# Performance work log

Measured on AMD Instinct MI355X. Metric: run time of the kernel, lower is better.

## Reference

```python
import math
import jax, jax.numpy as jnp
from jax import lax

D_MODEL = 1024
BATCH = 8
SEQ = 2048
DEPTH = 4

GRID_W = 64
CTX_LEN = 256
EPS = 1e-6
D_RNN = 1024
LRU_BLOCKS = 16
LRU_BW = D_RNN // LRU_BLOCKS
CONV_W = 4
CONV_LEFT = 2
LRU_C = 8.0
ATTN_HEADS = 8
ATTN_DH = D_MODEL // (2 * ATTN_HEADS)
D_QK = ATTN_HEADS * 2 * ATTN_DH
D_V = ATTN_HEADS * 2 * ATTN_DH
Q_BLOCK = 128
ROPE_THETA = 10000.0
ROPE_FREQS = ATTN_DH // 4
PEER_HEADS = 8
N_KEYS = 128
N_EXPERTS = N_KEYS * N_KEYS
PEER_DQ = 128
PEER_TOPK = 16
PEER_CHUNK = 32
D_IN = 2 * D_RNN + 2 * D_QK + D_V + 2 * D_MODEL
SPLIT_AT = (D_RNN, 2 * D_RNN, 2 * D_RNN + D_QK, 2 * D_RNN + 2 * D_QK,
            2 * D_RNN + 2 * D_QK + D_V, 2 * D_RNN + 2 * D_QK + D_V + D_MODEL)


def rmsnorm(x, g):
    xf = x.astype(jnp.float32)
    y = xf * lax.rsqrt(jnp.mean(xf * xf, axis=-1, keepdims=True) + EPS)
    return (y * g.astype(jnp.float32)).astype(x.dtype)


def modulate(h, shift, scale):
    return h * (1.0 + scale) + shift


def dwconv_centred(x, w, b):
    L = x.shape[1]
    xp = jnp.pad(x, ((0, 0), (CONV_LEFT, CONV_W - 1 - CONV_LEFT), (0, 0)))
    y = b
    for k in range(CONV_W):
        y = y + xp[:, k:k + L] * w[k]
    return y


def block_diag_linear(x, w, b):
    B, L, _ = x.shape
    xb = x.reshape(B, L, LRU_BLOCKS, LRU_BW)
    return jnp.einsum('blni,nij->blnj', xb, w).reshape(B, L, D_RNN) + b


def rglru_scan(u, w, b, lam, h0, reverse):
    uf = u.astype(jnp.float32)
    rec = jax.nn.sigmoid(block_diag_linear(u, w[0], b[0]).astype(jnp.float32))
    inp = jax.nn.sigmoid(block_diag_linear(u, w[1], b[1]).astype(jnp.float32))
    log_a = -LRU_C * rec * jax.nn.softplus(-lam.astype(jnp.float32))
    a = jnp.exp(log_a)
    drive = jnp.sqrt(-jnp.expm1(2.0 * log_a)) * (inp * uf)
    edge = -1 if reverse else 0
    drive = drive.at[:, edge].add(a[:, edge] * h0)

    def combine(earlier, later):
        return (earlier[0] * later[0], later[0] * earlier[1] + later[1])

    _, h = lax.associative_scan(combine, (a, drive), reverse=reverse, axis=1)
    return h, (h[:, 0] if reverse else h[:, -1])


def axial_rope_tables(n_tokens):
    rows = n_tokens // GRID_W
    row, col = jnp.meshgrid(jnp.arange(rows), jnp.arange(GRID_W), indexing='ij')
    pos = jnp.stack([row.reshape(-1), col.reshape(-1)], axis=-1).astype(jnp.float32)
    inv = ROPE_THETA ** (-jnp.arange(ROPE_FREQS, dtype=jnp.float32) / ROPE_FREQS)
    ang = pos[:, :, None] * inv
    return jnp.cos(ang), jnp.sin(ang)


def apply_rope(x, cos, sin):
    B, L, H, M, _ = x.shape
    xr = x.astype(jnp.float32).reshape(B, L, H, M, 2, 2, ROPE_FREQS)
    x1, x2 = xr[..., 0, :], xr[..., 1, :]
    c = cos[None, :, None, None]
    s = sin[None, :, None, None]
    out = jnp.stack([x1 * c - x2 * s, x2 * c + x1 * s], axis=-2)
    return out.reshape(x.shape).astype(x.dtype)


def diff_attend(q, k, v, lam):
    B, Lq = q.shape[:2]
    nb = Lq // Q_BLOCK
    qb = q.reshape(B, nb, Q_BLOCK, ATTN_HEADS, 2, ATTN_DH).swapaxes(0, 1)
    vf = v.astype(jnp.float32)

    def one_block(qi):
        s = jnp.einsum('bqhmd,bkhmd->bhmqk', qi, k, preferred_element_type=jnp.float32)
        p = jax.nn.softmax(s, axis=-1)
        w = p[:, :, 0] - lam * p[:, :, 1]
        return jnp.einsum('bhqk,bkhe->bqhe', w, vf)

    o = lax.map(one_block, qb)
    return o.swapaxes(0, 1).reshape(B, Lq, ATTN_HEADS, 2 * ATTN_DH)


def mixer(hx, hc, w_in, conv_w, conv_b, lru_w, lru_b, lru_lam, diff_lam, subln_g,
          w_br_lru, w_br_attn, w_out, lambda_init, cos, sin, update_ctx):
    B, L, _ = hx.shape
    C = hc.shape[1]
    dt = hx.dtype
    ul, gl, ql, kl, vl, gal, gbl = jnp.split(hx @ w_in, SPLIT_AT, axis=-1)
    uc, gc, qc, kc, vc, gac, gbc = jnp.split(hc @ w_in, SPLIT_AT, axis=-1)

    uc = dwconv_centred(uc, conv_w, conv_b)
    ul = dwconv_centred(ul, conv_w, conv_b)
    h0 = jnp.zeros((B, D_RNN), jnp.float32)
    hsum_c = jnp.zeros((B, C, D_RNN), jnp.float32)
    hsum_l = jnp.zeros((B, L, D_RNN), jnp.float32)
    for d, rev in enumerate((False, True)):
        h_c, state_c = rglru_scan(uc, lru_w[d], lru_b[d], lru_lam[d], h0, rev)
        h_l, _ = rglru_scan(ul, lru_w[d], lru_b[d], lru_lam[d], state_c, rev)
        hsum_c = hsum_c + h_c
        hsum_l = hsum_l + h_l

    def lru_branch(hsum, gate):
        return (hsum * jax.nn.gelu(gate.astype(jnp.float32))).astype(dt) @ w_br_lru

    lp = diff_lam.astype(jnp.float32)
    lam = jnp.exp(jnp.sum(lp[0] * lp[1])) - jnp.exp(jnp.sum(lp[2] * lp[3])) + lambda_init
    scale = ATTN_DH ** -0.5
    ql = apply_rope(ql.reshape(B, L, ATTN_HEADS, 2, ATTN_DH), cos, sin) * scale
    kl = apply_rope(kl.reshape(B, L, ATTN_HEADS, 2, ATTN_DH), cos, sin)
    qc = qc.reshape(B, C, ATTN_HEADS, 2, ATTN_DH) * scale
    kc = kc.reshape(B, C, ATTN_HEADS, 2, ATTN_DH)
    vl = vl.reshape(B, L, ATTN_HEADS, 2 * ATTN_DH)
    vc = vc.reshape(B, C, ATTN_HEADS, 2 * ATTN_DH)

    def attn_branch(q, k, v):
        o = rmsnorm(diff_attend(q, k, v, lam), subln_g) * (1.0 - lambda_init)
        return o.reshape(q.shape[0], q.shape[1], D_V).astype(dt) @ w_br_attn

    ya_l = attn_branch(ql, jnp.concatenate([kc, kl], axis=1), jnp.concatenate([vc, vl], axis=1))
    out_l = (jax.nn.sigmoid(gal) * lru_branch(hsum_l, gl) + jax.nn.sigmoid(gbl) * ya_l) @ w_out
    out_c = None
    if update_ctx:
        ya_c = attn_branch(qc, kc, vc)
        out_c = (jax.nn.sigmoid(gac) * lru_branch(hsum_c, gc) + jax.nn.sigmoid(gbc) * ya_c) @ w_out
    return out_l, out_c


def peer_ffn(h, wq, keys, u_tab, v_tab):
    B, L, D = h.shape
    q = (h @ wq).reshape(B, L, PEER_HEADS, 2, PEER_DQ // 2).astype(jnp.float32)
    s = jnp.einsum('blhpd,hpnd->blhpn', q, keys.astype(jnp.float32))
    v_top, i_top = lax.top_k(s, PEER_TOPK)
    cand = v_top[..., 0, :, None] + v_top[..., 1, None, :]
    best, pos = lax.top_k(cand.reshape(B, L, PEER_HEADS, PEER_TOPK * PEER_TOPK), PEER_TOPK)
    i1 = jnp.take_along_axis(i_top[..., 0, :], pos // PEER_TOPK, axis=-1)
    i2 = jnp.take_along_axis(i_top[..., 1, :], pos % PEER_TOPK, axis=-1)
    idx = i1 * N_KEYS + i2
    g = jax.nn.softmax(best, axis=-1)
    nc = L // PEER_CHUNK

    def chunk(a):
        return a.reshape((B, nc, PEER_CHUNK) + a.shape[2:]).swapaxes(0, 1)

    def body(args):
        hc, ic, gc = args
        act = jax.nn.gelu(jnp.einsum('btd,bthkd->bthk', hc, u_tab[ic]).astype(jnp.float32))
        return jnp.einsum('bthk,bthkd->btd', (act * gc).astype(h.dtype), v_tab[ic])

    y = lax.map(body, (chunk(h), chunk(idx), chunk(g)))
    return y.swapaxes(0, 1).reshape(B, L, D)


def setup_inputs(seed: int = 0) -> dict:
    key = jax.random.key(seed)
    ks = jax.random.split(key, 24)

    def nrm(k, shape, s):
        return jax.random.normal(k, shape, jnp.float32) * s

    D = D_MODEL
    u = jax.random.uniform(ks[13], (DEPTH, 2, D_RNN), jnp.float32, minval=0.9, maxval=0.999)
    a = u ** (1.0 / LRU_C)
    return {
        'x': nrm(ks[0], (BATCH, SEQ, D), 1.0),
        'c': nrm(ks[1], (BATCH, D), 1.0),
        'ctx': nrm(ks[2], (BATCH, CTX_LEN, D), 1.0),
        'c_ctx': nrm(ks[3], (D,), 1.0),
        'mod_w': nrm(ks[4], (DEPTH, D, 6 * D), 0.5 * D ** -0.5),
        'mod_b': nrm(ks[5], (DEPTH, 6 * D), 0.01),
        'norm1_g': 1.0 + nrm(ks[6], (DEPTH, D), 0.01),
        'norm2_g': 1.0 + nrm(ks[7], (DEPTH, D), 0.01),
        'w_in': nrm(ks[8], (DEPTH, D, D_IN), D ** -0.5),
        'conv_w': nrm(ks[9], (DEPTH, CONV_W, D_RNN), CONV_W ** -0.5),
        'conv_b': nrm(ks[10], (DEPTH, D_RNN), 0.01),
        'lru_w': nrm(ks[11], (DEPTH, 2, 2, LRU_BLOCKS, LRU_BW, LRU_BW), LRU_BW ** -0.5),
        'lru_b': nrm(ks[12], (DEPTH, 2, 2, D_RNN), 0.01),
        'lru_lam': jnp.log(a) - jnp.log1p(-a),
        'diff_lam': nrm(ks[14], (DEPTH, 4, ATTN_DH), 0.1),
        'subln_g': 1.0 + nrm(ks[15], (DEPTH, 2 * ATTN_DH), 0.01),
        'w_br_lru': nrm(ks[16], (DEPTH, D_RNN, D), D_RNN ** -0.5),
        'w_br_attn': nrm(ks[17], (DEPTH, D_V, D), D_V ** -0.5),
        'w_out': nrm(ks[18], (DEPTH, D, D), D ** -0.5),
        'peer_wq': nrm(ks[19], (DEPTH, D, PEER_HEADS * PEER_DQ), D ** -0.5),
        'peer_keys': nrm(ks[20], (DEPTH, PEER_HEADS, 2, N_KEYS, PEER_DQ // 2), (PEER_DQ // 2) ** -0.5),
        'peer_u': nrm(ks[21], (DEPTH, N_EXPERTS, D), D ** -0.5),
        'peer_v': nrm(ks[22], (DEPTH, N_EXPERTS, D), PEER_HEADS ** -0.5),
        'final_g': 1.0 + nrm(ks[23], (D,), 0.01),
    }


def reference(x, c, ctx, c_ctx, mod_w, mod_b, norm1_g, norm2_g, w_in, conv_w, conv_b,
              lru_w, lru_b, lru_lam, diff_lam, subln_g, w_br_lru, w_br_attn, w_out,
              peer_wq, peer_keys, peer_u, peer_v, final_g):
    L = x.shape[1]
    cos, sin = axial_rope_tables(L)
    s_lat = jax.nn.silu(c)
    s_ctx = jax.nn.silu(c_ctx)
    for li in range(DEPTH):
        update_ctx = li < DEPTH - 1
        lambda_init = 0.8 - 0.6 * math.exp(-0.3 * li)
        m_l = jnp.split((s_lat @ mod_w[li] + mod_b[li])[:, None, :], 6, axis=-1)
        m_c = jnp.split(s_ctx @ mod_w[li] + mod_b[li], 6, axis=-1)
        hx = modulate(rmsnorm(x, norm1_g[li]), m_l[0], m_l[1])
        hc = modulate(rmsnorm(ctx, norm1_g[li]), m_c[0], m_c[1])
        out_l, out_c = mixer(hx, hc, w_in[li], conv_w[li], conv_b[li], lru_w[li], lru_b[li],
                             lru_lam[li], diff_lam[li], subln_g[li], w_br_lru[li], w_br_attn[li],
                             w_out[li], lambda_init, cos, sin, update_ctx)
        x = x + m_l[2] * out_l
        x = x + m_l[5] * peer_ffn(modulate(rmsnorm(x, norm2_g[li]), m_l[3], m_l[4]),
                                  peer_wq[li], peer_keys[li], peer_u[li], peer_v[li])
        if update_ctx:
            ctx = ctx + m_c[2] * out_c
            ctx = ctx + m_c[5] * peer_ffn(modulate(rmsnorm(ctx, norm2_g[li]), m_c[3], m_c[4]),
                                          peer_wq[li], peer_keys[li], peer_u[li], peer_v[li])
    return rmsnorm(x, final_g)
```

## Files before the change

### kernel.hip

```cpp
#include <hip/hip_runtime.h>
#include <cstdio>
#include <cstdint>

#ifndef PROBE_CAT
#define PROBE_CAT 0
#endif
#ifndef PROBE_N
#define PROBE_N 1
#endif
#define PEER_DBG_SIMPLE_REDUCE 0
#define PEER_DBG_NAIVE_EPI 0
#ifndef OPT_LRU
#define OPT_LRU 1
#endif
constexpr int D = 1024, NBATCH = 8, SEQ = 2048, CTXL = 256, DEPTH = 4;
constexpr int ML = NBATCH * SEQ, MC = NBATCH * CTXL, MT = ML + MC;
constexpr int DIN = 7168;
constexpr int C_U = 0, C_GL = 1024, C_Q = 2048, C_K = 3072, C_V = 4096, C_GA = 5120, C_GB = 6144;
constexpr float EPS = 1e-6f;
constexpr int NTHREADS = 512, NWAVES = 8;

typedef unsigned short bf16_t;
__device__ __forceinline__ float bf2f(bf16_t v) { return __uint_as_float(((unsigned)v) << 16); }
__device__ __forceinline__ unsigned pk2(float lo, float hi) { unsigned r; asm("v_cvt_pk_bf16_f32 %0, %1, %2" : "=v"(r) : "v"(lo), "v"(hi)); return r; }
// ... 390 lines not shown
    return __uint_as_float(rr[0]) + __uint_as_float(rr[1]);
}

__device__ __forceinline__ void ph_norm(const P& p, int bid, int nb, const float* g, int li, int sh_i, int sc_i, int Mrows, bf16_t* out, bool from_inputs) {
    const int lane = otid() & 63, wave = otid() >> 6; const float* X = (const float*)(p.ws + WS_X); const float* MOD = (const float*)(p.ws + WS_MOD);
    for (int row = bid * 8 + wave; row < Mrows; row += nb * 8) {
        const float4* xr = (const float4*)(from_inputs ? (row < ML ? p.x + (size_t)row * D : p.ctx + (size_t)(row - ML) * D) : X + (size_t)row * D); float4 v[4]; float ss = 0;
#pragma unroll
        for (int j = 0; j < 4; ++j) { v[j] = xr[64 * j + lane]; ss += v[j].x * v[j].x + v[j].y * v[j].y + v[j].z * v[j].z + v[j].w * v[j].w; }
        const float rs = rsqrtf(wave_sum(ss) * (1.f / D) + EPS);
        const float* mrow = MOD + ((size_t)li * 9 + row_mod_idx(row)) * 6144;
#pragma unroll
        for (int j = 0; j < 4; ++j) { const int c0 = (64 * j + lane) * 4; const float4 gg = *(const float4*)(g + c0), sh = *(const float4*)(mrow + sh_i * 1024 + c0), sc = *(const float4*)(mrow + sc_i * 1024 + c0);
            ushort4 o; o.x = f2bf(v[j].x * rs * gg.x * (1.f + sc.x) + sh.x); o.y = f2bf(v[j].y * rs * gg.y * (1.f + sc.y) + sh.y); o.z = f2bf(v[j].z * rs * gg.z * (1.f + sc.z) + sh.z); o.w = f2bf(v[j].w * rs * gg.w * (1.f + sc.w) + sh.w);
            *(ushort4*)(out + (size_t)row * D + c0) = o; }
    }
}
namespace att {
using bf16x8 = __attribute__((ext_vector_type(8))) short;
using s16x4  = __attribute__((ext_vector_type(4))) short;
using f32x16 = __attribute__((ext_vector_type(16))) float;
using u32x4  = __attribute__((ext_vector_type(4))) unsigned;
constexpr int QBLK = 32, KVBLK = 64;
constexpr float SCALE = 0.125f, THR = 8.f;
constexpr int SHM_V = KVBLK * 128 * 2, SHM_K = KVBLK * 64 * 2;
constexpr int OFF_V = 0, OFF_K = 2 * SHM_V, OFF_WS = OFF_K + 2 * SHM_K, OFF_OST = OFF_WS + 8 * 64 * 4, LDS_TOTAL = OFF_OST + 8 * 8192;
#define AT_KSWZ(row, colB) ((row) * 128 + ((colB) ^ ((((row) >> 1) & 7) << 4)))
#define AT_SBAR() __builtin_amdgcn_sched_barrier(0)
__device__ __forceinline__ int crow(int r, int hi) { return (r & 3) + 8 * (r >> 2) + 4 * hi; }
__device__ __forceinline__ unsigned cvtpk(float lo, float hi) { unsigned r; asm volatile("v_cvt_pk_bf16_f32 %0, %1, %2" : "=v"(r) : "v"(lo), "v"(hi)); return r; }

__device__ __forceinline__ void partialSM(f32x16& p0, f32x16& p1, float& m_reg, float& mn, float& alpha) {
  constexpr float C = SCALE * 1.4426950408889634f;
  float pmax = p0[0];
#pragma unroll
  for (int r = 1; r < 16; ++r) pmax = fmaxf(pmax, p0[r]);
#pragma unroll
  for (int r = 0; r < 16; ++r) pmax = fmaxf(pmax, p1[r]);
  { auto rr = __builtin_amdgcn_permlane32_swap(__float_as_uint(pmax), __float_as_uint(pmax), false, false);
    pmax = fmaxf(__uint_as_float(rr[0]), __uint_as_float(rr[1])); }
  if (__builtin_expect(__all(pmax - m_reg <= THR / SCALE), 1)) { mn = m_reg; alpha = 1.f; }
  else { mn = fmaxf(m_reg, pmax); alpha = __builtin_amdgcn_exp2f((m_reg - mn) * C); m_reg = mn; }
  const float mnC = -mn * C;
#pragma unroll
  for (int r = 0; r < 16; ++r) p0[r] = fmaf(p0[r], C, mnC);
#pragma unroll
  for (int r = 0; r < 16; ++r) p1[r] = fmaf(p1[r], C, mnC);
#pragma unroll
  for (int r = 0; r < 16; ++r) p0[r] = __builtin_amdgcn_exp2f(p0[r]);
}
__device__ __forceinline__ void finishSM(f32x16& p0, f32x16& p1, float alpha, float& l_reg, bf16x8& pa0, bf16x8& pa1, bf16x8& pa2, bf16x8& pa3) {
#pragma unroll
  for (int r = 0; r < 16; ++r) p1[r] = __builtin_amdgcn_exp2f(p1[r]);
  float ps = 0;
#pragma unroll
  for (int r = 0; r < 16; ++r) ps += p0[r];
#pragma unroll
  for (int r = 0; r < 16; ++r) ps += p1[r];
  { auto rr = __builtin_amdgcn_permlane32_swap(__float_as_uint(ps), __float_as_uint(ps), false, false);
    ps = __uint_as_float(rr[0]) + __uint_as_float(rr[1]); }
  l_reg = l_reg * alpha + ps;
#define AT_PK4(P, BASE, OUT) do { unsigned a0 = cvtpk(P[BASE + 0], P[BASE + 1]), a1 = cvtpk(P[BASE + 2], P[BASE + 3]);   \
    unsigned b0 = cvtpk(P[BASE + 4], P[BASE + 5]), b1 = cvtpk(P[BASE + 6], P[BASE + 7]);                              \
    auto r0 = __builtin_amdgcn_permlane32_swap(a0, b0, false, false); auto r1 = __builtin_amdgcn_permlane32_swap(a1, b1, false, false); \
    u32x4 w = {r0[0], r1[0], r0[1], r1[1]}; OUT = *reinterpret_cast<bf16x8*>(&w); } while (0)
  AT_PK4(p0, 0, pa0); AT_PK4(p0, 8, pa1); AT_PK4(p1, 0, pa2); AT_PK4(p1, 8, pa3);
#undef AT_PK4
}
__device__ __forceinline__ void qkt(f32x16& p0, f32x16& p1, const char* Ks, const bf16x8* qr, int r32, int hi) {
  p0 = f32x16{}; p1 = f32x16{};
#pragma unroll
  for (int d0 = 0; d0 < 4; ++d0) { const int cb = (d0 * 16 + hi * 8) * 2;
    const bf16x8 b0 = *reinterpret_cast<const bf16x8*>(Ks + AT_KSWZ(r32, cb));
    const bf16x8 b1 = *reinterpret_cast<const bf16x8*>(Ks + AT_KSWZ(32 + r32, cb));
    p0 = __builtin_amdgcn_mfma_f32_32x32x16_bf16(b0, qr[d0], p0, 0, 0, 0);
    p1 = __builtin_amdgcn_mfma_f32_32x32x16_bf16(b1, qr[d0], p1, 0, 0, 0); }
}
__device__ __forceinline__ int v_st(int k, int c) { const int kk = (k & ~0xC) | ((k & 4) << 1) | ((k & 8) >> 1); return ((kk >> 3) * 4 + (c >> 5)) * 512 + ((kk & 7) * 32 + (c & 31)) * 2; }
__device__ __forceinline__ int v_rd_base(int lane) { return ((lane & 3) << 3) | (((lane >> 2) & 3) << 6) | (((lane >> 4) & 1) << 5) | (((lane >> 5) & 1) << 8); }
constexpr int v_rd_off(int d0, int ks, int half) { return d0 * 512 + ks * 4096 + half * 2048; }
template <int OFF> __device__ __forceinline__ s16x4 tr_read(int vb) {
  s16x4 r; asm volatile("ds_read_b64_tr_b16 %0, %1 offset:%2" : "=&v"(r) : "v"(vb), "i"(OFF) : "memory"); return r;
}
template <int D0> __device__ __forceinline__ void pv_one(f32x16& od, int vb, bf16x8 pa0, bf16x8 pa1, bf16x8 pa2, bf16x8 pa3) {
  const s16x4 l0 = tr_read<v_rd_off(D0, 0, 0)>(vb), h0 = tr_read<v_rd_off(D0, 0, 1)>(vb), l1 = tr_read<v_rd_off(D0, 1, 0)>(vb), h1 = tr_read<v_rd_off(D0, 1, 1)>(vb);
  const s16x4 l2 = tr_read<v_rd_off(D0, 2, 0)>(vb), h2 = tr_read<v_rd_off(D0, 2, 1)>(vb), l3 = tr_read<v_rd_off(D0, 3, 0)>(vb), h3 = tr_read<v_rd_off(D0, 3, 1)>(vb);
  asm volatile("s_waitcnt lgkmcnt(0)" ::: "memory"); AT_SBAR();
#define AT_PK(L, H) (bf16x8){L[0], L[1], L[2], L[3], H[0], H[1], H[2], H[3]}
  od = __builtin_amdgcn_mfma_f32_32x32x16_bf16(pa0, AT_PK(l0, h0), od, 0, 0, 0);
  od = __builtin_amdgcn_mfma_f32_32x32x16_bf16(pa1, AT_PK(l1, h1), od, 0, 0, 0);
  od = __builtin_amdgcn_mfma_f32_32x32x16_bf16(pa2, AT_PK(l2, h2), od, 0, 0, 0);
  od = __builtin_amdgcn_mfma_f32_32x32x16_bf16(pa3, AT_PK(l3, h3), od, 0, 0, 0);
#undef AT_PK
}
__device__ __forceinline__ void pv_d0(f32x16* o, int vb, bf16x8 pa0, bf16x8 pa1, bf16x8 pa2, bf16x8 pa3) {
  pv_one<0>(o[0], vb, pa0, pa1, pa2, pa3); pv_one<1>(o[1], vb, pa0, pa1, pa2, pa3); pv_one<2>(o[2], vb, pa0, pa1, pa2, pa3); pv_one<3>(o[3], vb, pa0, pa1, pa2, pa3);
}

__device__ __forceinline__ void attn_unit(const bf16_t* __restrict__ PROJ, bf16_t* __restrict__ ATT, float* stash, int h, int qrow0, int NT, int ctx0, int lat0, bool is_ctx,
                                          float lam, float osc, const float* __restrict__ sg, char* lds) {
  const int tid = otid(), wid = tid >> 6, lane = tid & 63, r32 = lane & 31, hi = lane >> 5;
  char* V_lds = lds + OFF_V; char* K_lds = lds + OFF_K;
  float* wsf = (float*)(lds + OFF_WS) + wid * 64; float* li_l = wsf; float* al_l = wsf + 32;
  const int sr = tid >> 4, sc = (tid & 15) * 8, vst0 = v_st(sr, sc), vst1 = v_st(32 + sr, sc);
  const int kr = tid >> 3, kcb = (tid & 7) * 16, kst = AT_KSWZ(kr, kcb);
  const int vb0 = (int)(uintptr_t)V_lds + v_rd_base(lane);
#define AT_TROW(j) (is_ctx ? ctx0 + (j) * 64 : ((j) < 4 ? ctx0 + (j) * 64 : lat0 + ((j) - 4) * 64))
  f32x16 o[4];
  const int moff0 = wid * 64 * 64 + lane;
  for (int m = 0; m < 2; ++m) {
    __syncthreads();
    const unsigned voffV0 = (unsigned)((sr * DIN + C_V + h * 128 + sc) * 2), voffV1 = voffV0 + 32u * DIN * 2u, voffK = (unsigned)((kr * DIN + C_K + h * 128 + m * 64) * 2 + kcb);
    bf16x8 qr[4];
    { const bf16_t* Qw = PROJ + (size_t)(qrow0 + wid * QBLK + r32) * DIN + C_Q + h * 128 + m * 64 + hi * 8;
#pragma unroll
      for (int d0 = 0; d0 < 4; ++d0) qr[d0] = *reinterpret_cast<const bf16x8*>(Qw + d0 * 16); }
    float m_reg = -1e30f, l_reg = 0.f;
#pragma unroll
    for (int d = 0; d < 4; ++d) o[d] = f32x16{};
    struct { bf16x8 vs0, vs1, ks0; } sr_[2];
#define AT_SLOAD(i, j) do { size_t to_ = (size_t)(AT_TROW(j)) * (DIN * 2); asm volatile("" : "+s"(to_)); const char* tb_ = (const char*)PROJ + to_;     sr_[i].vs0 = *reinterpret_cast<const bf16x8*>(tb_ + voffV0); sr_[i].vs1 = *reinterpret_cast<const bf16x8*>(tb_ + voffV1); \
    sr_[i].ks0 = *reinterpret_cast<const bf16x8*>(tb_ + voffK); } while (0)
#define AT_SWRITE(b, i) do { *(bf16x8*)(V_lds + (b) * SHM_V + vst0) = sr_[i].vs0; *(bf16x8*)(V_lds + (b) * SHM_V + vst1) = sr_[i].vs1; *(bf16x8*)(K_lds + (b) * SHM_K + kst) = sr_[i].ks0; } while (0)
#define AT_SWAIT() asm volatile("s_waitcnt vmcnt(3)" ::: "memory")
#define AT_RESC(a) do { if (__any((a) < 1.f)) { if (hi == 0) al_l[r32] = (a); asm volatile("s_waitcnt lgkmcnt(0)" ::: "memory"); \
    _Pragma("unroll") for (int d = 0; d < 4; ++d) _Pragma("unroll") for (int r = 0; r < 16; ++r) o[d][r] *= al_l[crow(r, hi)]; } } while (0)
    f32x16 pA0, pA1, pB0, pB1; float mnA, mnB, alA, alB; bf16x8 pa0, pa1, pa2, pa3;
    constexpr int SE = 0, SO = 1;
    AT_SLOAD(SE, 0); asm volatile("s_waitcnt vmcnt(0)" ::: "memory"); AT_SWRITE(0, SE); __syncthreads();
    qkt(pA0, pA1, K_lds, qr, r32, hi); partialSM(pA0, pA1, m_reg, mnA, alA);
    AT_SLOAD(SO, 1); if (2 < NT) AT_SLOAD(SE, 2);
    AT_SWAIT(); AT_SWRITE(1, SO); __syncthreads();
    for (int j = 1; j + 1 < NT; j += 2) {
      AT_SBAR(); qkt(pB0, pB1, K_lds + SHM_K, qr, r32, hi);
      finishSM(pA0, pA1, alA, l_reg, pa0, pa1, pa2, pa3); AT_SBAR();
      AT_SLOAD(SO, j + 2); AT_SBAR();
      pv_d0(o, vb0, pa0, pa1, pa2, pa3); partialSM(pB0, pB1, m_reg, mnB, alB);
      __syncthreads(); AT_SWAIT(); AT_SWRITE(0, SE);
      AT_RESC(alB); __syncthreads();
      AT_SBAR(); qkt(pA0, pA1, K_lds, qr, r32, hi);
      finishSM(pB0, pB1, alB, l_reg, pa0, pa1, pa2, pa3); AT_SBAR();
      if (j + 3 < NT) AT_SLOAD(SE, j + 3);
      AT_SBAR();
      pv_d0(o, vb0 + SHM_V, pa0, pa1, pa2, pa3); partialSM(pA0, pA1, m_reg, mnA, alA);
      __syncthreads(); AT_SWAIT(); AT_SWRITE(1, SO);
      AT_RESC(alA); __syncthreads();
    }
    AT_SBAR(); qkt(pB0, pB1, K_lds + SHM_K, qr, r32, hi);
    finishSM(pA0, pA1, alA, l_reg, pa0, pa1, pa2, pa3); AT_SBAR();
    pv_d0(o, vb0, pa0, pa1, pa2, pa3); partialSM(pB0, pB1, m_reg, mnB, alB);
    __syncthreads(); AT_RESC(alB);
    finishSM(pB0, pB1, alB, l_reg, pa0, pa1, pa2, pa3); AT_SBAR();
    pv_d0(o, vb0 + SHM_V, pa0, pa1, pa2, pa3);
    if (hi == 0) li_l[r32] = l_reg;
    asm volatile("s_waitcnt lgkmcnt(0)" ::: "memory");
    float rli[16];
#pragma unroll
    for (int r = 0; r < 16; ++r) rli[r] = __builtin_amdgcn_rcpf(li_l[crow(r, hi)]);
    if (m == 0) {
#pragma unroll
      for (int d0 = 0; d0 < 4; ++d0) { int mo_ = moff0 + d0 * 1024; asm volatile("" : "+v"(mo_)); float* ms = stash + mo_;
#pragma unroll
        for (int r = 0; r < 16; ++r) ms[r * 64] = o[d0][r] * rli[r]; }
    } else {
#pragma unroll
      for (int d0 = 0; d0 < 4; ++d0) { int mo_ = moff0 + d0 * 1024; asm volatile("" : "+v"(mo_)); const float* ms = stash + mo_;
#pragma unroll
        for (int r = 0; r < 16; ++r) o[d0][r] = ms[r * 64] - lam * (o[d0][r] * rli[r]); }
    }
#undef AT_SLOAD
#undef AT_SWRITE
#undef AT_SWAIT
#undef AT_RESC
  }
  float rs[16];
#pragma unroll
  for (int r = 0; r < 16; ++r) { float s = o[0][r] * o[0][r] + o[1][r] * o[1][r] + o[2][r] * o[2][r] + o[3][r] * o[3][r];
    s += swz_xor<1>(s); s += swz_xor<2>(s); s += swz_xor<4>(s); s += swz_xor<8>(s); s += swz_xor<16>(s);
    rs[r] = rsqrtf(s * (1.f / 128.f) + EPS) * osc; }
  float sgv[4];
#pragma unroll
  for (int d0 = 0; d0 < 4; ++d0) sgv[d0] = sg[d0 * 32 + r32];
  bf16_t* stg = (bf16_t*)(lds + OFF_OST) + wid * 4096;
#pragma unroll
  for (int r = 0; r < 16; ++r) { const int orow = crow(r, hi);
#pragma unroll
    for (int d0 = 0; d0 < 4; ++d0) stg[orow * 128 + d0 * 32 + r32] = f2bf(o[d0][r] * rs[r] * sgv[d0]); }
  asm volatile("s_waitcnt lgkmcnt(0)" ::: "memory");
  bf16_t* Ow = ATT + (size_t)(qrow0 + wid * QBLK) * D + h * 128;
#pragma unroll
  for (int i = 0; i < 8; ++i) { const int row = i * 4 + (lane >> 4), ch = lane & 15; const u32x4 v = *(const u32x4*)(stg + row * 128 + ch * 8); *(u32x4*)(Ow + (size_t)row * D + ch * 8) = v; }
#undef AT_TROW
}
#undef AT_KSWZ
#undef AT_SBAR
}

__device__ __forceinline__ void ph_attn(const P& p, int li, bool do_ctx, int bid, int nb, unsigned char* lds) {
    const bf16_t* PROJ = (const bf16_t*)(p.ws + WS_PROJ); bf16_t* ATT = (bf16_t*)(p.ws + WS_ATT);
    const float lam = ((const float*)(p.ws + WS_LAM))[li]; const float osc = 1.f - lambda_init_of(li);
    const int vcu = (nb % 8 == 0) ? (bid % 8) * (nb / 8) + bid / 8 : bid;
    float* stash = (float*)(p.ws + WS_STASH) + (size_t)bid * (8 * 64 * 64);
    const int nlat = 512, nctx = do_ctx ? 64 : 0;
    for (int u = vcu; u < nlat; u += nb) { const int b = u >> 6, h = (u >> 3) & 7, qb = u & 7;
        att::attn_unit(PROJ, ATT, stash, h, b * 2048 + qb * 256, 36, ML + b * 256, b * 2048, false, lam, osc, p.subln_g + li * 128, (char*)lds); }
    { const int first = 0; const int span = nb - first;
      for (int v = bid - first; v >= 0 && v < nctx; v += span) { const int b = v >> 3, h = v & 7;
        att::attn_unit(PROJ, ATT, stash, h, ML + b * 256, 4, ML + b * 256, b * 2048, true, lam, osc, p.subln_g + li * 128, (char*)lds); } }
}
namespace lru {
using bf16x8 = __attribute__((ext_vector_type(8))) short;
using f32x16 = __attribute__((ext_vector_type(16))) float;
using u32x4  = __attribute__((ext_vector_type(4))) unsigned;
constexpr int T = 256;
constexpr int L_URAW = 0, L_UCF = 33280, L_UCB = L_UCF + 32768, L_GLT = L_UCB + 256 * 144, L_LAT = L_GLT + 16384, L_SUMS = L_LAT + 16384, L_BW = L_SUMS + 8192, L_END = L_BW + 8192;
__device__ __forceinline__ float fast_sigmoid(float x) { return __builtin_amdgcn_rcpf(1.f + __expf(-x)); }
__device__ __forceinline__ float one_minus_exp(float x, float a) {
    float pl = 1.f / 5040.f; pl = fmaf(pl, x, 1.f / 720.f); pl = fmaf(pl, x, 1.f / 120.f); pl = fmaf(pl, x, 1.f / 24.f); pl = fmaf(pl, x, 1.f / 6.f); pl = fmaf(pl, x, 0.5f); pl = fmaf(pl, x, 1.f);
    return x > -0.5f ? -x * pl : 1.f - a * a; }
__device__ __forceinline__ float fast_gelu(float x) { const float u = 0.7978845608028654f * (x + 0.044715f * x * x * x); return x * fast_sigmoid(2.f * u); }
}

__device__ __forceinline__ void ph_lru(const P& p, int li, int bid, int nb, unsigned char* lds) {
    using namespace lru;
    const bf16_t* PROJ = (const bf16_t*)(p.ws + WS_PROJ); float* HF = (float*)(p.ws + WS_HF); bf16_t* LA = (bf16_t*)(p.ws + WS_LA);
    const int tid = otid(), wave = tid >> 6, lane = tid & 63, r32 = lane & 31, hi = lane >> 5, tt = wave;
    const int c = r32;
    const int sub = tt * 2 + hi;
    float* UCF = (float*)(lds + L_UCF); float* SUMS = (float*)(lds + L_SUMS);
    for (int item = bid; item < 256; item += nb) {
        const int b = item >> 5, n = (item >> 1) & 15, hfi = item & 1; const int ch0 = n * 64, cb32 = ch0 + hfi * 32;
// ... 527 lines not shown
```

Baseline: 6.132 ms.

## Rewrite differential attention inner loop with direct-to-LDS DMA and interleaved MFMA/softmax

Replaces the attention unit's register-staged K/V loads with global_load_lds direct-to-LDS transfers into a triple-buffered ring. It software-pipelines QK^T MFMAs against exp/pack of the previous tile and PV MFMAs against exp of the next, with sched barriers. Softmax now uses a lazy max with a row-sum accumulated per lane and reduced once at the end. The per-unit loop is merged into one loop over latent and context units. This aims to hide memory and softmax latency behind matrix ops, at the cost of complex hand-scheduled code with subtle synchronisation and numerical-threshold risks.

```diff
diff --git a/kernel.hip b/kernel.hip
--- a/kernel.hip
+++ b/kernel.hip
@@ -436,141 +436,139 @@
 using f32x16 = __attribute__((ext_vector_type(16))) float;
 using u32x4  = __attribute__((ext_vector_type(4))) unsigned;
 constexpr int QBLK = 32, KVBLK = 64;
-constexpr float SCALE = 0.125f, THR = 8.f;
-constexpr int SHM_V = KVBLK * 128 * 2, SHM_K = KVBLK * 64 * 2;
-constexpr int OFF_V = 0, OFF_K = 2 * SHM_V, OFF_WS = OFF_K + 2 * SHM_K, OFF_OST = OFF_WS + 8 * 64 * 4, LDS_TOTAL = OFF_OST + 8 * 8192;
-#define AT_KSWZ(row, colB) ((row) * 128 + ((colB) ^ ((((row) >> 1) & 7) << 4)))
+constexpr float C2 = 0.125f * 1.4426950408889634f;
+constexpr int KSLOT = 8192;
+constexpr int OFF_K = 0, OFF_V = 3 * KSLOT, OFF_WS = OFF_V + 6 * KSLOT, OFF_OST = OFF_WS + 8 * 256, LDS_TOTAL = OFF_OST + 8 * 8192;
 #define AT_SBAR() __builtin_amdgcn_sched_barrier(0)
+#define AT_PIN(x) asm volatile("" : "+v"(x))
+#define AT_MFMA(a, b, c) __builtin_amdgcn_mfma_f32_32x32x16_bf16(a, b, c, 0, 0, 0)
+#define AT_WAIT_BAR(N) asm volatile("s_waitcnt vmcnt(" #N ") lgkmcnt(0)\n\ts_barrier" ::: "memory")
 __device__ __forceinline__ int crow(int r, int hi) { return (r & 3) + 8 * (r >> 2) + 4 * hi; }
-__device__ __forceinline__ unsigned cvtpk(float lo, float hi) { unsigned r; asm volatile("v_cvt_pk_bf16_f32 %0, %1, %2" : "=v"(r) : "v"(lo), "v"(hi)); return r; }
-
-__device__ __forceinline__ void partialSM(f32x16& p0, f32x16& p1, float& m_reg, float& mn, float& alpha) {
-  constexpr float C = SCALE * 1.4426950408889634f;
-  float pmax = p0[0];
-#pragma unroll
-  for (int r = 1; r < 16; ++r) pmax = fmaxf(pmax, p0[r]);
-#pragma unroll
-  for (int r = 0; r < 16; ++r) pmax = fmaxf(pmax, p1[r]);
-  { auto rr = __builtin_amdgcn_permlane32_swap(__float_as_uint(pmax), __float_as_uint(pmax), false, false);
-    pmax = fmaxf(__uint_as_float(rr[0]), __uint_as_float(rr[1])); }
-  if (__builtin_expect(__all(pmax - m_reg <= THR / SCALE), 1)) { mn = m_reg; alpha = 1.f; }
-  else { mn = fmaxf(m_reg, pmax); alpha = __builtin_amdgcn_exp2f((m_reg - mn) * C); m_reg = mn; }
-  const float mnC = -mn * C;
-#pragma unroll
-  for (int r = 0; r < 16; ++r) p0[r] = fmaf(p0[r], C, mnC);
-#pragma unroll
-  for (int r = 0; r < 16; ++r) p1[r] = fmaf(p1[r], C, mnC);
-#pragma unroll
-  for (int r = 0; r < 16; ++r) p0[r] = __builtin_amdgcn_exp2f(p0[r]);
-}
-__device__ __forceinline__ void finishSM(f32x16& p0, f32x16& p1, float alpha, float& l_reg, bf16x8& pa0, bf16x8& pa1, bf16x8& pa2, bf16x8& pa3) {
-#pragma unroll
-  for (int r = 0; r < 16; ++r) p1[r] = __builtin_amdgcn_exp2f(p1[r]);
-  float ps = 0;
-#pragma unroll
-  for (int r = 0; r < 16; ++r) ps += p0[r];
-#pragma unroll
-  for (int r = 0; r < 16; ++r) ps += p1[r];
-  { auto rr = __builtin_amdgcn_permlane32_swap(__float_as_uint(ps), __float_as_uint(ps), false, false);
-    ps = __uint_as_float(rr[0]) + __uint_as_float(rr[1]); }
-  l_reg = l_reg * alpha + ps;
-#define AT_PK4(P, BASE, OUT) do { unsigned a0 = cvtpk(P[BASE + 0], P[BASE + 1]), a1 = cvtpk(P[BASE + 2], P[BASE + 3]);   \
-    unsigned b0 = cvtpk(P[BASE + 4], P[BASE + 5]), b1 = cvtpk(P[BASE + 6], P[BASE + 7]);                              \
-    auto r0 = __builtin_amdgcn_permlane32_swap(a0, b0, false, false); auto r1 = __builtin_amdgcn_permlane32_swap(a1, b1, false, false); \
-    u32x4 w = {r0[0], r1[0], r0[1], r1[1]}; OUT = *reinterpret_cast<bf16x8*>(&w); } while (0)
-  AT_PK4(p0, 0, pa0); AT_PK4(p0, 8, pa1); AT_PK4(p1, 0, pa2); AT_PK4(p1, 8, pa3);
-#undef AT_PK4
-}
-__device__ __forceinline__ void qkt(f32x16& p0, f32x16& p1, const char* Ks, const bf16x8* qr, int r32, int hi) {
-  p0 = f32x16{}; p1 = f32x16{};
-#pragma unroll
-  for (int d0 = 0; d0 < 4; ++d0) { const int cb = (d0 * 16 + hi * 8) * 2;
-    const bf16x8 b0 = *reinterpret_cast<const bf16x8*>(Ks + AT_KSWZ(r32, cb));
-    const bf16x8 b1 = *reinterpret_cast<const bf16x8*>(Ks + AT_KSWZ(32 + r32, cb));
-    p0 = __builtin_amdgcn_mfma_f32_32x32x16_bf16(b0, qr[d0], p0, 0, 0, 0);
-    p1 = __builtin_amdgcn_mfma_f32_32x32x16_bf16(b1, qr[d0], p1, 0, 0, 0); }
-}
-__device__ __forceinline__ int v_st(int k, int c) { const int kk = (k & ~0xC) | ((k & 4) << 1) | ((k & 8) >> 1); return ((kk >> 3) * 4 + (c >> 5)) * 512 + ((kk & 7) * 32 + (c & 31)) * 2; }
-__device__ __forceinline__ int v_rd_base(int lane) { return ((lane & 3) << 3) | (((lane >> 2) & 3) << 6) | (((lane >> 4) & 1) << 5) | (((lane >> 5) & 1) << 8); }
-constexpr int v_rd_off(int d0, int ks, int half) { return d0 * 512 + ks * 4096 + half * 2048; }
-template <int OFF> __device__ __forceinline__ s16x4 tr_read(int vb) {
-  s16x4 r; asm volatile("ds_read_b64_tr_b16 %0, %1 offset:%2" : "=&v"(r) : "v"(vb), "i"(OFF) : "memory"); return r;
-}
-template <int D0> __device__ __forceinline__ void pv_one(f32x16& od, int vb, bf16x8 pa0, bf16x8 pa1, bf16x8 pa2, bf16x8 pa3) {
-  const s16x4 l0 = tr_read<v_rd_off(D0, 0, 0)>(vb), h0 = tr_read<v_rd_off(D0, 0, 1)>(vb), l1 = tr_read<v_rd_off(D0, 1, 0)>(vb), h1 = tr_read<v_rd_off(D0, 1, 1)>(vb);
-  const s16x4 l2 = tr_read<v_rd_off(D0, 2, 0)>(vb), h2 = tr_read<v_rd_off(D0, 2, 1)>(vb), l3 = tr_read<v_rd_off(D0, 3, 0)>(vb), h3 = tr_read<v_rd_off(D0, 3, 1)>(vb);
-  asm volatile("s_waitcnt lgkmcnt(0)" ::: "memory"); AT_SBAR();
-#define AT_PK(L, H) (bf16x8){L[0], L[1], L[2], L[3], H[0], H[1], H[2], H[3]}
-  od = __builtin_amdgcn_mfma_f32_32x32x16_bf16(pa0, AT_PK(l0, h0), od, 0, 0, 0);
-  od = __builtin_amdgcn_mfma_f32_32x32x16_bf16(pa1, AT_PK(l1, h1), od, 0, 0, 0);
-  od = __builtin_amdgcn_mfma_f32_32x32x16_bf16(pa2, AT_PK(l2, h2), od, 0, 0, 0);
-  od = __builtin_amdgcn_mfma_f32_32x32x16_bf16(pa3, AT_PK(l3, h3), od, 0, 0, 0);
-#undef AT_PK
-}
-__device__ __forceinline__ void pv_d0(f32x16* o, int vb, bf16x8 pa0, bf16x8 pa1, bf16x8 pa2, bf16x8 pa3) {
-  pv_one<0>(o[0], vb, pa0, pa1, pa2, pa3); pv_one<1>(o[1], vb, pa0, pa1, pa2, pa3); pv_one<2>(o[2], vb, pa0, pa1, pa2, pa3); pv_one<3>(o[3], vb, pa0, pa1, pa2, pa3);
-}
-
-__device__ __forceinline__ void attn_unit(const bf16_t* __restrict__ PROJ, bf16_t* __restrict__ ATT, float* stash, int h, int qrow0, int NT, int ctx0, int lat0, bool is_ctx,
+__device__ __forceinline__ unsigned cvtpk(float lo, float hi) { unsigned r; asm("v_cvt_pk_bf16_f32 %0, %1, %2" : "=v"(r) : "v"(lo), "v"(hi)); return r; }
+__device__ __forceinline__ void glds16(unsigned voff, const void* sbase, unsigned lds_base) {
+    unsigned sv; asm volatile("s_mov_b32 %0, m0\n\ts_mov_b32 m0, %3\n\ts_nop 0\n\tglobal_load_lds_dwordx4 %1, %2\n\ts_mov_b32 m0, %0" : "=&s"(sv) : "v"(voff), "s"(sbase), "s"(lds_base) : "memory"); }
+typedef __attribute__((address_space(3))) const char* lds_cptr;
+typedef short v4i16_t __attribute__((ext_vector_type(4)));
+__device__ __forceinline__ void kload2(bf16x8* kf, lds_cptr kp, int d0) { kf[2 * d0] = *(const __attribute__((address_space(3))) bf16x8*)(kp + d0 * 2048); kf[2 * d0 + 1] = *(const __attribute__((address_space(3))) bf16x8*)(kp + d0 * 2048 + 512); }
+__device__ __forceinline__ s16x4 vtr(lds_cptr p) { return __builtin_bit_cast(s16x4, __builtin_amdgcn_ds_read_tr16_b64_v4i16((__attribute__((address_space(3))) v4i16_t*)p)); }
+#define AT_MX3(a, b, c) __builtin_fmaxf(__builtin_fmaxf((a), (b)), (c))
+__device__ __forceinline__ float rowmax(const f32x16& p0, const f32x16& p1) {
+    float a = AT_MX3(p0[0], p0[1], p1[0]), b = AT_MX3(p0[2], p0[3], p1[1]); a = AT_MX3(a, p1[2], p1[3]);
+#pragma unroll
+    for (int r = 4; r < 16; r += 4) { a = AT_MX3(a, p0[r], p0[r + 1]); b = AT_MX3(b, p0[r + 2], p0[r + 3]); a = AT_MX3(a, p1[r], p1[r + 1]); b = AT_MX3(b, p1[r + 2], p1[r + 3]); }
+    float m = __builtin_fmaxf(a, b); auto rr = __builtin_amdgcn_permlane32_swap(__float_as_uint(m), __float_as_uint(m), false, false);
+    return __builtin_fmaxf(__uint_as_float(rr[0]), __uint_as_float(rr[1])); }
+
+__device__ __forceinline__ void attn_unit(const bf16_t* __restrict__ PROJ, bf16_t* __restrict__ ATT, float* stash, int h, int qrow0, int NT, int ctx0, int lat0,
                                           float lam, float osc, const float* __restrict__ sg, char* lds) {
-  const int tid = otid(), wid = tid >> 6, lane = tid & 63, r32 = lane & 31, hi = lane >> 5;
-  char* V_lds = lds + OFF_V; char* K_lds = lds + OFF_K;
-  float* wsf = (float*)(lds + OFF_WS) + wid * 64; float* li_l = wsf; float* al_l = wsf + 32;
-  const int sr = tid >> 4, sc = (tid & 15) * 8, vst0 = v_st(sr, sc), vst1 = v_st(32 + sr, sc);
-  const int kr = tid >> 3, kcb = (tid & 7) * 16, kst = AT_KSWZ(kr, kcb);
-  const int vb0 = (int)(uintptr_t)V_lds + v_rd_base(lane);
-#define AT_TROW(j) (is_ctx ? ctx0 + (j) * 64 : ((j) < 4 ? ctx0 + (j) * 64 : lat0 + ((j) - 4) * 64))
+  const int tid = otid(), lane = tid & 63, r32 = lane & 31, hi = lane >> 5; const int wid = __builtin_amdgcn_readfirstlane(tid >> 6);
+  const unsigned lds0 = (unsigned)(uintptr_t)lds; float* wsf = (float*)(lds + OFF_WS) + wid * 64;
+  const unsigned kdst = lds0 + OFF_K + wid * 1024, vdst = lds0 + OFF_V + wid * 1024;
+  const lds_cptr vp0 = (lds_cptr)lds + OFF_V + ((lane >> 4) & 1) * 32 + (lane & 3) * 8 + (4 * hi + ((lane & 15) >> 2)) * 64;
+  const lds_cptr kp0 = (lds_cptr)lds + OFF_K + hi * 1024 + r32 * 16;
+  const unsigned voffV = (unsigned)(((16 * (wid & 3) + (lane >> 2)) * DIN + C_V + h * 128 + (wid >> 2) * 32 + (lane & 3) * 8) * 2);
   f32x16 o[4];
   const int moff0 = wid * 64 * 64 + lane;
+#define AT_TBASE(t) ((const char*)PROJ + (size_t)((t) < 4 ? ctx0 + (t) * 64 : lat0 + ((t) - 4) * 64) * (size_t)(DIN * 2))
+#define AT_RFL(x) ((unsigned)__builtin_amdgcn_readfirstlane((int)(x)))
+#define AT_DMA_K(t, slot) glds16(voffK, AT_TBASE(t), AT_RFL(kdst + (slot)))
+#define AT_DMA_V(t, slot) do { const char* tb_ = AT_TBASE(t); glds16(voffV, tb_, AT_RFL(vdst + 2 * (slot))); glds16(voffV, tb_ + 128, AT_RFL(vdst + 2 * (slot) + 8192)); } while (0)
   for (int m = 0; m < 2; ++m) {
+    const unsigned voffK = (unsigned)((lane * DIN + C_K + h * 128 + m * 64 + wid * 8) * 2);
     __syncthreads();
-    const unsigned voffV0 = (unsigned)((sr * DIN + C_V + h * 128 + sc) * 2), voffV1 = voffV0 + 32u * DIN * 2u, voffK = (unsigned)((kr * DIN + C_K + h * 128 + m * 64) * 2 + kcb);
+    AT_DMA_K(0, 0); AT_DMA_V(0, 0); AT_DMA_K(1, KSLOT);
     bf16x8 qr[4];
     { const bf16_t* Qw = PROJ + (size_t)(qrow0 + wid * QBLK + r32) * DIN + C_Q + h * 128 + m * 64 + hi * 8;
 #pragma unroll
       for (int d0 = 0; d0 < 4; ++d0) qr[d0] = *reinterpret_cast<const bf16x8*>(Qw + d0 * 16); }
-    float m_reg = -1e30f, l_reg = 0.f;
+    float mhat = 0.f, l_reg = 0.f;
 #pragma unroll
     for (int d = 0; d < 4; ++d) o[d] = f32x16{};
-    struct { bf16x8 vs0, vs1, ks0; } sr_[2];
-#define AT_SLOAD(i, j) do { size_t to_ = (size_t)(AT_TROW(j)) * (DIN * 2); asm volatile("" : "+s"(to_)); const char* tb_ = (const char*)PROJ + to_;     sr_[i].vs0 = *reinterpret_cast<const bf16x8*>(tb_ + voffV0); sr_[i].vs1 = *reinterpret_cast<const bf16x8*>(tb_ + voffV1); \
-    sr_[i].ks0 = *reinterpret_cast<const bf16x8*>(tb_ + voffK); } while (0)
-#define AT_SWRITE(b, i) do { *(bf16x8*)(V_lds + (b) * SHM_V + vst0) = sr_[i].vs0; *(bf16x8*)(V_lds + (b) * SHM_V + vst1) = sr_[i].vs1; *(bf16x8*)(K_lds + (b) * SHM_K + kst) = sr_[i].ks0; } while (0)
-#define AT_SWAIT() asm volatile("s_waitcnt vmcnt(3)" ::: "memory")
-#define AT_RESC(a) do { if (__any((a) < 1.f)) { if (hi == 0) al_l[r32] = (a); asm volatile("s_waitcnt lgkmcnt(0)" ::: "memory"); \
-    _Pragma("unroll") for (int d = 0; d < 4; ++d) _Pragma("unroll") for (int r = 0; r < 16; ++r) o[d][r] *= al_l[crow(r, hi)]; } } while (0)
-    f32x16 pA0, pA1, pB0, pB1; float mnA, mnB, alA, alB; bf16x8 pa0, pa1, pa2, pa3;
-    constexpr int SE = 0, SO = 1;
-    AT_SLOAD(SE, 0); asm volatile("s_waitcnt vmcnt(0)" ::: "memory"); AT_SWRITE(0, SE); __syncthreads();
-    qkt(pA0, pA1, K_lds, qr, r32, hi); partialSM(pA0, pA1, m_reg, mnA, alA);
-    AT_SLOAD(SO, 1); if (2 < NT) AT_SLOAD(SE, 2);
-    AT_SWAIT(); AT_SWRITE(1, SO); __syncthreads();
-    for (int j = 1; j + 1 < NT; j += 2) {
-      AT_SBAR(); qkt(pB0, pB1, K_lds + SHM_K, qr, r32, hi);
-      finishSM(pA0, pA1, alA, l_reg, pa0, pa1, pa2, pa3); AT_SBAR();
-      AT_SLOAD(SO, j + 2); AT_SBAR();
-      pv_d0(o, vb0, pa0, pa1, pa2, pa3); partialSM(pB0, pB1, m_reg, mnB, alB);
-      __syncthreads(); AT_SWAIT(); AT_SWRITE(0, SE);
-      AT_RESC(alB); __syncthreads();
-      AT_SBAR(); qkt(pA0, pA1, K_lds, qr, r32, hi);
-      finishSM(pB0, pB1, alB, l_reg, pa0, pa1, pa2, pa3); AT_SBAR();
-      if (j + 3 < NT) AT_SLOAD(SE, j + 3);
+    const f32x16 zero16 = f32x16{};
+    bool resc = false;
+    f32x16 pA0, pA1, pB0, pB1; bf16x8 kf[8]; s16x4 vlo[8], vhi[8]; u32x4 pw0, pw1, pw2, pw3;
+    int sl_prev = 0, sl_cur = 0, sl_next = KSLOT;
+#define AT_ROT() do { sl_prev = sl_cur; sl_cur = sl_next; sl_next = (sl_next == 2 * KSLOT) ? 0 : sl_next + KSLOT; } while (0)
+#define AT_EX(v) __builtin_amdgcn_exp2f(__builtin_fmaf((v), C2, nmh))
+#define AT_RESC() do { if (resc) { _Pragma("unroll") for (int d_ = 0; d_ < 4; ++d_) _Pragma("unroll") for (int r = 0; r < 16; ++r) o[d_][r] *= wsf[crow(r, hi)]; } } while (0)
+    AT_DMA_K(2, 2 * KSLOT);
+    AT_WAIT_BAR(4);
+    _Pragma("unroll") for (int d0 = 0; d0 < 4; ++d0) kload2(kf, kp0, d0);
+    pA0 = AT_MFMA(kf[0], qr[0], zero16); pA1 = AT_MFMA(kf[1], qr[0], zero16); pA0 = AT_MFMA(kf[2], qr[1], pA0); pA1 = AT_MFMA(kf[3], qr[1], pA1);
+    pA0 = AT_MFMA(kf[4], qr[2], pA0); pA1 = AT_MFMA(kf[5], qr[2], pA1); pA0 = AT_MFMA(kf[6], qr[3], pA0); pA1 = AT_MFMA(kf[7], qr[3], pA1);
+    { const float rm = rowmax(pA0, pA1); mhat = rm * C2; const float nmh = -mhat;
+#pragma unroll
+      for (int r = 0; r < 16; ++r) { pA0[r] = AT_EX(pA0[r]); pA1[r] = AT_EX(pA1[r]); } }
+    AT_WAIT_BAR(0);
+    AT_DMA_K(3, 0); AT_DMA_V(1, KSLOT); AT_ROT();
+    _Pragma("unroll") for (int d0 = 0; d0 < 4; ++d0) kload2(kf, kp0 + sl_cur, d0);
+    AT_WAIT_BAR(3);
+#define AT_PKW(P, i) cvtpk(P[i], P[i + 1])
+#define AT_PAF(k) __builtin_bit_cast(bf16x8, pw##k)
+#define AT_VFR(i) (bf16x8){vlo[i][0], vlo[i][1], vlo[i][2], vlo[i][3], vhi[i][0], vhi[i][1], vhi[i][2], vhi[i][3]}
+#define AT_VRD(i) do { vlo[i] = vtr(vp_ + (((i) >> 2) * 4096 + ((i) & 3) * 1024)); vhi[i] = vtr(vp_ + (((i) >> 2) * 4096 + ((i) & 3) * 1024 + 512)); } while (0)
+#define AT_VRDX(i) do { vlo[i] = vtr(vp_ + ((((i) >> 2) + 2) * 4096 + ((i) & 3) * 1024)); vhi[i] = vtr(vp_ + ((((i) >> 2) + 2) * 4096 + ((i) & 3) * 1024 + 512)); AT_SBAR(); } while (0)
+#define AT_KRD(G, d0) do { if (G) { kload2(kf, kp0 + sl_next, d0); AT_SBAR(); } } while (0)
+#define AT_GAPA(MF, a0, a1, a2, a3, W0, W1, PW) do { MF; sacc += a0; sacc += a1; sacc += a2; sacc += a3; W0; W1; AT_PIN(PW); AT_PIN(sacc); AT_SBAR(); } while (0)
+#define AT_GAPB(MF, X, i) do { MF; X[i] = AT_EX(X[i]); X[i + 1] = AT_EX(X[i + 1]); AT_PIN(X); AT_SBAR(); } while (0)
+#define AT_STEP(C0, C1, P0, P1, t, GK, GV, GL) do { AT_SBAR(); \
+    const lds_cptr vp_ = vp0 + 2 * sl_prev; \
+    AT_VRD(0); AT_SBAR(); float sacc = P0[0] + P0[1]; \
+                          AT_GAPA(C0 = AT_MFMA(kf[0], qr[0], zero16), P0[2], P0[3], P0[4], P0[5],     pw0[0] = AT_PKW(P0, 0),  pw0[1] = AT_PKW(P0, 2),  pw0); \
+    AT_VRD(4); AT_SBAR(); AT_GAPA(C1 = AT_MFMA(kf[1], qr[0], zero16), P0[6], P0[7], P0[8], P0[9],     pw0[2] = AT_PKW(P0, 4),  pw0[3] = AT_PKW(P0, 6),  pw0); \
+    AT_VRD(1); AT_SBAR(); AT_GAPA(C0 = AT_MFMA(kf[2], qr[1], C0),     P0[10], P0[11], P0[12], P0[13], pw1[0] = AT_PKW(P0, 8),  pw1[1] = AT_PKW(P0, 10), pw1); \
+    AT_VRD(5); AT_SBAR(); AT_GAPA(C1 = AT_MFMA(kf[3], qr[1], C1),     P0[14], P0[15], P1[0], P1[1],   pw1[2] = AT_PKW(P0, 12), pw1[3] = AT_PKW(P0, 14), pw1); \
+    AT_VRD(2); AT_SBAR(); AT_GAPA(C0 = AT_MFMA(kf[4], qr[2], C0),     P1[2], P1[3], P1[4], P1[5],     pw2[0] = AT_PKW(P1, 0),  pw2[1] = AT_PKW(P1, 2),  pw2); \
+    AT_VRD(6); AT_SBAR(); AT_GAPA(C1 = AT_MFMA(kf[5], qr[2], C1),     P1[6], P1[7], P1[8], P1[9],     pw2[2] = AT_PKW(P1, 4),  pw2[3] = AT_PKW(P1, 6),  pw2); \
+    AT_VRD(3); AT_SBAR(); AT_GAPA(C0 = AT_MFMA(kf[6], qr[3], C0),     P1[10], P1[11], P1[12], P1[13], pw3[0] = AT_PKW(P1, 8),  pw3[1] = AT_PKW(P1, 10), pw3); \
+    AT_VRD(7); AT_SBAR(); AT_GAPA(C1 = AT_MFMA(kf[7], qr[3], C1),     P1[14], P1[15], 0.f, 0.f,       pw3[2] = AT_PKW(P1, 12), pw3[3] = AT_PKW(P1, 14), pw3); \
+    l_reg += sacc; \
+    if (GK) AT_DMA_K((t) + 3, sl_cur); if (GV) AT_DMA_V((t) + 1, sl_next);                                \
+    { const float rm = __builtin_fmaf(rowmax(C0, C1), C2, -mhat); resc = false;                         \
+      if (__builtin_expect(__any(rm > 8.f), 0)) { const float dl = __builtin_fmaxf(rm, 0.f); mhat += dl;     \
+          const float f = __builtin_amdgcn_exp2f(-dl); l_reg *= f; if (hi == 0) wsf[r32] = f; resc = true; } } \
+    const float nmh = -mhat; AT_SBAR(); \
+    AT_GAPB(o[0] = AT_MFMA(AT_PAF(0), AT_VFR(0), o[0]), C0, 0);  AT_VRDX(0); AT_GAPB(o[1] = AT_MFMA(AT_PAF(0), AT_VFR(4), o[1]), C0, 2);  AT_VRDX(4); \
+    AT_GAPB(o[0] = AT_MFMA(AT_PAF(1), AT_VFR(1), o[0]), C0, 4);  AT_VRDX(1); AT_GAPB(o[1] = AT_MFMA(AT_PAF(1), AT_VFR(5), o[1]), C0, 6);  AT_VRDX(5); \
+    AT_GAPB(o[0] = AT_MFMA(AT_PAF(2), AT_VFR(2), o[0]), C0, 8);  AT_VRDX(2); AT_GAPB(o[1] = AT_MFMA(AT_PAF(2), AT_VFR(6), o[1]), C0, 10); AT_VRDX(6); \
+    AT_GAPB(o[0] = AT_MFMA(AT_PAF(3), AT_VFR(3), o[0]), C0, 12); AT_VRDX(3); AT_GAPB(o[1] = AT_MFMA(AT_PAF(3), AT_VFR(7), o[1]), C0, 14); AT_VRDX(7); \
+    AT_GAPB(o[2] = AT_MFMA(AT_PAF(0), AT_VFR(0), o[2]), C1, 0);  AT_KRD(GL, 0); AT_GAPB(o[3] = AT_MFMA(AT_PAF(0), AT_VFR(4), o[3]), C1, 2);  AT_KRD(GL, 1); \
+    AT_GAPB(o[2] = AT_MFMA(AT_PAF(1), AT_VFR(1), o[2]), C1, 4);  AT_KRD(GL, 2); AT_GAPB(o[3] = AT_MFMA(AT_PAF(1), AT_VFR(5), o[3]), C1, 6);  AT_KRD(GL, 3); \
+    AT_GAPB(o[2] = AT_MFMA(AT_PAF(2), AT_VFR(2), o[2]), C1, 8);  AT_GAPB(o[3] = AT_MFMA(AT_PAF(2), AT_VFR(6), o[3]), C1, 10); \
+    AT_GAPB(o[2] = AT_MFMA(AT_PAF(3), AT_VFR(3), o[2]), C1, 12); AT_GAPB(o[3] = AT_MFMA(AT_PAF(3), AT_VFR(7), o[3]), C1, 14); \
+    } while (0)
+    int t = 1;
+    for (; t + 5 < NT; t += 2) {
+        AT_STEP(pB0, pB1, pA0, pA1, t, true, true, true);     AT_WAIT_BAR(3); AT_RESC(); AT_ROT();
+        AT_STEP(pA0, pA1, pB0, pB1, t + 1, true, true, true); AT_WAIT_BAR(3); AT_RESC(); AT_ROT();
+    }
+#define AT_ENDW(tt) do { if ((tt) + 3 < NT) { AT_WAIT_BAR(3); } else if ((tt) + 2 < NT) { AT_WAIT_BAR(2); } else { AT_WAIT_BAR(0); } } while (0)
+    for (; t + 1 < NT; t += 2) {
+        AT_STEP(pB0, pB1, pA0, pA1, t, (t + 3 < NT), (t + 1 < NT), (t + 1 < NT));         AT_ENDW(t);     AT_RESC(); AT_ROT();
+        AT_STEP(pA0, pA1, pB0, pB1, t + 1, (t + 4 < NT), (t + 2 < NT), (t + 2 < NT));     AT_ENDW(t + 1); AT_RESC(); AT_ROT();
+    }
+    AT_STEP(pB0, pB1, pA0, pA1, NT - 1, false, false, false); AT_RESC();
+    { float sacc = pB0[0] + pB0[1];
+#pragma unroll
+      for (int r = 2; r < 16; ++r) sacc += pB0[r];
+#pragma unroll
+      for (int r = 0; r < 16; ++r) sacc += pB1[r];
+      l_reg += sacc;
+      pw0 = (u32x4){AT_PKW(pB0, 0), AT_PKW(pB0, 2), AT_PKW(pB0, 4), AT_PKW(pB0, 6)}; pw1 = (u32x4){AT_PKW(pB0, 8), AT_PKW(pB0, 10), AT_PKW(pB0, 12), AT_PKW(pB0, 14)};
+      pw2 = (u32x4){AT_PKW(pB1, 0), AT_PKW(pB1, 2), AT_PKW(pB1, 4), AT_PKW(pB1, 6)}; pw3 = (u32x4){AT_PKW(pB1, 8), AT_PKW(pB1, 10), AT_PKW(pB1, 12), AT_PKW(pB1, 14)};
+      const lds_cptr vp_ = vp0 + 2 * sl_cur; _Pragma("unroll") for (int i = 0; i < 8; ++i) AT_VRD(i);
+      o[0] = AT_MFMA(AT_PAF(0), AT_VFR(0), o[0]); o[1] = AT_MFMA(AT_PAF(0), AT_VFR(4), o[1]); o[0] = AT_MFMA(AT_PAF(1), AT_VFR(1), o[0]); o[1] = AT_MFMA(AT_PAF(1), AT_VFR(5), o[1]);
+      o[0] = AT_MFMA(AT_PAF(2), AT_VFR(2), o[0]); o[1] = AT_MFMA(AT_PAF(2), AT_VFR(6), o[1]); o[0] = AT_MFMA(AT_PAF(3), AT_VFR(3), o[0]); o[1] = AT_MFMA(AT_PAF(3), AT_VFR(7), o[1]);
       AT_SBAR();
-      pv_d0(o, vb0 + SHM_V, pa0, pa1, pa2, pa3); partialSM(pA0, pA1, m_reg, mnA, alA);
-      __syncthreads(); AT_SWAIT(); AT_SWRITE(1, SO);
-      AT_RESC(alA); __syncthreads();
-    }
-    AT_SBAR(); qkt(pB0, pB1, K_lds + SHM_K, qr, r32, hi);
-    finishSM(pA0, pA1, alA, l_reg, pa0, pa1, pa2, pa3); AT_SBAR();
-    pv_d0(o, vb0, pa0, pa1, pa2, pa3); partialSM(pB0, pB1, m_reg, mnB, alB);
-    __syncthreads(); AT_RESC(alB);
-    finishSM(pB0, pB1, alB, l_reg, pa0, pa1, pa2, pa3); AT_SBAR();
-    pv_d0(o, vb0 + SHM_V, pa0, pa1, pa2, pa3);
-    if (hi == 0) li_l[r32] = l_reg;
+      _Pragma("unroll") for (int i = 0; i < 8; ++i) AT_VRDX(i);
+      o[2] = AT_MFMA(AT_PAF(0), AT_VFR(0), o[2]); o[3] = AT_MFMA(AT_PAF(0), AT_VFR(4), o[3]); o[2] = AT_MFMA(AT_PAF(1), AT_VFR(1), o[2]); o[3] = AT_MFMA(AT_PAF(1), AT_VFR(5), o[3]);
+      o[2] = AT_MFMA(AT_PAF(2), AT_VFR(2), o[2]); o[3] = AT_MFMA(AT_PAF(2), AT_VFR(6), o[3]); o[2] = AT_MFMA(AT_PAF(3), AT_VFR(3), o[2]); o[3] = AT_MFMA(AT_PAF(3), AT_VFR(7), o[3]); }
+    { auto rr = __builtin_amdgcn_permlane32_swap(__float_as_uint(l_reg), __float_as_uint(l_reg), false, false); l_reg = __uint_as_float(rr[0]) + __uint_as_float(rr[1]); }
+    if (hi == 0) wsf[32 + r32] = l_reg;
     asm volatile("s_waitcnt lgkmcnt(0)" ::: "memory");
     float rli[16];
 #pragma unroll
-    for (int r = 0; r < 16; ++r) rli[r] = __builtin_amdgcn_rcpf(li_l[crow(r, hi)]);
+    for (int r = 0; r < 16; ++r) rli[r] = __builtin_amdgcn_rcpf(wsf[32 + crow(r, hi)]);
     if (m == 0) {
 #pragma unroll
       for (int d0 = 0; d0 < 4; ++d0) { int mo_ = moff0 + d0 * 1024; asm volatile("" : "+v"(mo_)); float* ms = stash + mo_;
@@ -582,11 +580,24 @@
 #pragma unroll
         for (int r = 0; r < 16; ++r) o[d0][r] = ms[r * 64] - lam * (o[d0][r] * rli[r]); }
     }
-#undef AT_SLOAD
-#undef AT_SWRITE
-#undef AT_SWAIT
+#undef AT_ROT
+#undef AT_EX
 #undef AT_RESC
+#undef AT_PKW
+#undef AT_PAF
+#undef AT_VFR
+#undef AT_VRD
+#undef AT_VRDX
+#undef AT_KRD
+#undef AT_GAPA
+#undef AT_GAPB
+#undef AT_STEP
+#undef AT_ENDW
   }
+#undef AT_TBASE
+#undef AT_RFL
+#undef AT_DMA_K
+#undef AT_DMA_V
   float rs[16];
 #pragma unroll
   for (int r = 0; r < 16; ++r) { float s = o[0][r] * o[0][r] + o[1][r] * o[1][r] + o[2][r] * o[2][r] + o[3][r] * o[3][r];
@@ -604,10 +615,12 @@
   bf16_t* Ow = ATT + (size_t)(qrow0 + wid * QBLK) * D + h * 128;
 #pragma unroll
   for (int i = 0; i < 8; ++i) { const int row = i * 4 + (lane >> 4), ch = lane & 15; const u32x4 v = *(const u32x4*)(stg + row * 128 + ch * 8); *(u32x4*)(Ow + (size_t)row * D + ch * 8) = v; }
-#undef AT_TROW
-}
-#undef AT_KSWZ
+}
 #undef AT_SBAR
+#undef AT_PIN
+#undef AT_MFMA
+#undef AT_WAIT_BAR
+#undef AT_MX3
 }
 
 __device__ __forceinline__ void ph_attn(const P& p, int li, bool do_ctx, int bid, int nb, unsigned char* lds) {
@@ -616,11 +629,11 @@
     const int vcu = (nb % 8 == 0) ? (bid % 8) * (nb / 8) + bid / 8 : bid;
     float* stash = (float*)(p.ws + WS_STASH) + (size_t)bid * (8 * 64 * 64);
     const int nlat = 512, nctx = do_ctx ? 64 : 0;
-    for (int u = vcu; u < nlat; u += nb) { const int b = u >> 6, h = (u >> 3) & 7, qb = u & 7;
-        att::attn_unit(PROJ, ATT, stash, h, b * 2048 + qb * 256, 36, ML + b * 256, b * 2048, false, lam, osc, p.subln_g + li * 128, (char*)lds); }
-    { const int first = 0; const int span = nb - first;
-      for (int v = bid - first; v >= 0 && v < nctx; v += span) { const int b = v >> 3, h = v & 7;
-        att::attn_unit(PROJ, ATT, stash, h, ML + b * 256, 4, ML + b * 256, b * 2048, true, lam, osc, p.subln_g + li * 128, (char*)lds); } }
+    const int klat = vcu < nlat ? (nlat - vcu + nb - 1) / nb : 0;
+    for (int k = 0;; ++k) { int h, qrow0, NT; int b;
+        if (k < klat) { const int u = vcu + k * nb; b = u >> 6; h = (u >> 3) & 7; qrow0 = b * 2048 + (u & 7) * 256; NT = 36; }
+        else { const int v = bid + (k - klat) * nb; if (v >= nctx) break; b = v >> 3; h = v & 7; qrow0 = ML + b * 256; NT = 4; }
+        att::attn_unit(PROJ, ATT, stash, h, qrow0, NT, ML + b * 256, b * 2048, lam, osc, p.subln_g + li * 128, (char*)lds); }
 }
 namespace lru {
 using bf16x8 = __attribute__((ext_vector_type(8))) short;
```

Result: faster. 6.003 ms (median of 2 runs) (-2.1%).
